# Performance work log

Measured on AMD Instinct MI355X. Metric: run time of the kernel, lower is better.

## Reference

```python
"""Hybrid decoder trunk: DEPTH post-norm (DeepNorm) layers, each a single mixer sub-layer with
parallel head groups: forgetting attention (FoX), chunkwise retention (RetNet) and stick-breaking
attention, all reading the same residual-stream input through one combined input projection,
each branch gated by SiLU(gate), concatenated over head groups into one output projection.

Inputs:
  x           (BATCH, SEQ, D_MODEL)
  w_in        (DEPTH, D_MODEL, 4*D_MIX + N_FOX_HEADS)   columns: [q | k | v | gate | forget-gate logits]
  b_fgate     (DEPTH, N_FOX_HEADS)
  ret_gn_gain (DEPTH, D_RET)
  w_out       (DEPTH, D_MIX, D_MODEL)
  ln_gain     (DEPTH, D_MODEL)
  ln_bias     (DEPTH, D_MODEL)
Output: (BATCH, SEQ, D_MODEL)
"""
import jax, jax.numpy as jnp
from jax import lax

D_MODEL = 1024
BATCH = 16
SEQ = 2048
DEPTH = 2

HEAD_DIM = 64
N_FOX_HEADS = 6
N_RET_HEADS = 6
N_SB_HEADS = 4
N_HEADS = N_FOX_HEADS + N_RET_HEADS + N_SB_HEADS
D_MIX = N_HEADS * HEAD_DIM
D_RET = N_RET_HEADS * HEAD_DIM
Q_BLOCK = 128
RET_CHUNK = 128
ROPE_BASE = 10000.0
LN_EPS = 1e-5
GN_EPS = 1e-5
DEEPNORM_ALPHA = (2 * DEPTH) ** 0.25
DEEPNORM_BETA = (8 * DEPTH) ** -0.25
FGATE_BIAS_MEAN = 3.0


def _layernorm(x, gain, bias):
    xf = x.astype(jnp.float32)
    mu = jnp.mean(xf, axis=-1, keepdims=True)
    var = jnp.mean(jnp.square(xf - mu), axis=-1, keepdims=True)
    return ((xf - mu) * lax.rsqrt(var + LN_EPS) * gain + bias).astype(x.dtype)


def _rotary(t, pos):
    half = t.shape[-1] // 2
    inv_freq = 1.0 / (ROPE_BASE ** (jnp.arange(half, dtype=jnp.float32) / half))
    ang = pos[:, None] * inv_freq[None, :]
    cos, sin = jnp.cos(ang), jnp.sin(ang)
    t1, t2 = t[..., :half], t[..., half:]
    return jnp.concatenate([t1 * cos - t2 * sin, t1 * sin + t2 * cos], axis=-1)


def _to_blocks(t, n_blocks, block):
    B, H = t.shape[0], t.shape[1]
    t = t.reshape((B, H, n_blocks, block) + t.shape[3:])
    return jnp.moveaxis(t, 2, 0)


def _from_blocks(o):
    nb, B, H, blk, d = o.shape
    return o.transpose(1, 0, 3, 2, 4).reshape(B, nb * blk, H * d)


def _fox_attention(q, k, v, c):
    B, H, S, d = q.shape
    nb = S // Q_BLOCK
    scale = d ** -0.5
    k_pos = jnp.arange(S)

    def block(args):
        qi, ci, i = args
        q_pos = i * Q_BLOCK + jnp.arange(Q_BLOCK)
        s = jnp.einsum('bhqd,bhkd->bhqk', qi, k).astype(jnp.float32) * scale
        s = s + ci[..., None] - c[:, :, None, :]
        s = jnp.where(k_pos[None, :] <= q_pos[:, None], s, -jnp.inf)
        p = jax.nn.softmax(s, axis=-1)
        return jnp.einsum('bhqk,bhkd->bhqd', p.astype(v.dtype), v)

    o = lax.map(block, (_to_blocks(q, nb, Q_BLOCK), _to_blocks(c, nb, Q_BLOCK), jnp.arange(nb)))
    return _from_blocks(o)


def _stick_breaking(q, k, v):
    B, H, S, d = q.shape
    nb = S // Q_BLOCK
    scale = d ** -0.5
    k_pos = jnp.arange(S)

    def block(args):
        qi, i = args
        q_pos = i * Q_BLOCK + jnp.arange(Q_BLOCK)
        z = jnp.einsum('bhqd,bhkd->bhqk', qi, k).astype(jnp.float32) * scale
        strict = k_pos[None, :] < q_pos[:, None]
        log_rem = jnp.where(strict, jax.nn.log_sigmoid(-z), 0.0)
        tail = lax.cumsum(log_rem, axis=3, reverse=True) - log_rem
        log_a = jax.nn.log_sigmoid(z) + tail
        a = jnp.where(strict, jnp.exp(log_a), 0.0)
        return jnp.einsum('bhqk,bhkd->bhqd', a.astype(v.dtype), v)

    o = lax.map(block, (_to_blocks(q, nb, Q_BLOCK), jnp.arange(nb)))
    return _from_blocks(o)


def _retention(q, k, v, gn_gain):
    B, H, S, d = q.shape
    C = RET_CHUNK
    nc = S // C
    pos = jnp.arange(S, dtype=jnp.float32)
    q = _rotary(q, pos)
    k = _rotary(k, pos) * (d ** -0.5)
    log_g = jnp.log(1.0 - 2.0 ** (-5.0 - jnp.arange(H, dtype=jnp.float32)))
    idx = jnp.arange(C, dtype=jnp.float32)
    diff = idx[:, None] - idx[None, :]
    intra_decay = jnp.where(diff >= 0, jnp.exp(jnp.maximum(diff, 0.0)[None] * log_g[:, None, None]), 0.0)
    query_decay = jnp.exp((idx[None, :] + 1.0) * log_g[:, None])
    key_decay = jnp.exp((C - 1.0 - idx[None, :]) * log_g[:, None])
    chunk_decay = jnp.exp(C * log_g)

    def step(state, inp):
        qc, kc, vc = inp
        scores = jnp.einsum('bhnd,bhmd->bhnm', qc, kc) * intra_decay
        o = jnp.einsum('bhnm,bhmv->bhnv', scores, vc)
        o = o + jnp.einsum('bhnd,bhdv->bhnv', qc, state) * query_decay[:, :, None]
        new_state = chunk_decay[:, None, None] * state + jnp.einsum(
            'bhmd,bhmv->bhdv', kc * key_decay[:, :, None], vc)
        return new_state, o

    state0 = jnp.zeros((B, H, d, d), jnp.float32)
    _, o = lax.scan(step, state0, (_to_blocks(q, nc, C), _to_blocks(k, nc, C), _to_blocks(v, nc, C)))
    o = o.transpose(1, 0, 3, 2, 4)
    o = o.reshape(B, S, H, d)
    mu = jnp.mean(o, axis=-1, keepdims=True)
    var = jnp.mean(jnp.square(o - mu), axis=-1, keepdims=True)
    o = (o - mu) * lax.rsqrt(var + GN_EPS) * gn_gain.astype(jnp.float32).reshape(H, d)
    return o.reshape(B, S, H * d)


def _hybrid_layer(x, w_in, b_fgate, gn_gain, w_out, ln_gain, ln_bias):
    B, S, _ = x.shape
    proj = jnp.einsum('bsd,de->bse', x, w_in)
    q = proj[..., :D_MIX]
    k = proj[..., D_MIX:2 * D_MIX]
    v = proj[..., 2 * D_MIX:3 * D_MIX]
    gate = proj[..., 3 * D_MIX:4 * D_MIX]
    f_logit = (proj[..., 4 * D_MIX:] + b_fgate).astype(jnp.float32)

    def heads(t):
        return t.reshape(B, S, N_HEADS, HEAD_DIM).transpose(0, 2, 1, 3)

    q, k, v = heads(q), heads(k), heads(v)
    f0, f1 = 0, N_FOX_HEADS
    r0, r1 = N_FOX_HEADS, N_FOX_HEADS + N_RET_HEADS

    c = lax.cumsum(jax.nn.log_sigmoid(f_logit), axis=1).transpose(0, 2, 1)
    o_fox = _fox_attention(q[:, f0:f1], k[:, f0:f1], v[:, f0:f1], c)
    o_ret = _retention(q[:, r0:r1].astype(jnp.float32), k[:, r0:r1].astype(jnp.float32),
                       v[:, r0:r1].astype(jnp.float32), gn_gain).astype(x.dtype)
    o_sb = _stick_breaking(q[:, r1:], k[:, r1:], v[:, r1:])

    y = jnp.concatenate([o_fox.astype(x.dtype), o_ret, o_sb.astype(x.dtype)], axis=-1) * jax.nn.silu(gate)
    out = jnp.einsum('bse,ed->bsd', y, w_out)
    return _layernorm(DEEPNORM_ALPHA * x + out, ln_gain, ln_bias)


def setup_inputs(seed: int = 0) -> dict:
    key = jax.random.key(seed)
    ks = jax.random.split(key, 10)
    std_in = D_MODEL ** -0.5
    x = jax.random.normal(ks[0], (BATCH, SEQ, D_MODEL), jnp.float32)
    w_qk = jax.random.normal(ks[1], (DEPTH, D_MODEL, 2 * D_MIX), jnp.float32) * std_in
    w_v = jax.random.normal(ks[2], (DEPTH, D_MODEL, D_MIX), jnp.float32) * (std_in * DEEPNORM_BETA)
    w_g = jax.random.normal(ks[3], (DEPTH, D_MODEL, D_MIX), jnp.float32) * std_in
    w_f = jax.random.normal(ks[4], (DEPTH, D_MODEL, N_FOX_HEADS), jnp.float32) * std_in
    w_in = jnp.concatenate([w_qk, w_v, w_g, w_f], axis=-1)
    b_fgate = FGATE_BIAS_MEAN + jax.random.normal(ks[5], (DEPTH, N_FOX_HEADS), jnp.float32)
    ret_gn_gain = 1.0 + 0.02 * jax.random.normal(ks[6], (DEPTH, D_RET), jnp.float32)
    w_out = jax.random.normal(ks[7], (DEPTH, D_MIX, D_MODEL), jnp.float32) * (D_MIX ** -0.5 * DEEPNORM_BETA)
    ln_gain = 1.0 + 0.02 * jax.random.normal(ks[8], (DEPTH, D_MODEL), jnp.float32)
    ln_bias = 0.02 * jax.random.normal(ks[9], (DEPTH, D_MODEL), jnp.float32)
    return {'x': x, 'w_in': w_in, 'b_fgate': b_fgate, 'ret_gn_gain': ret_gn_gain,
            'w_out': w_out, 'ln_gain': ln_gain, 'ln_bias': ln_bias}


def reference(x, w_in, b_fgate, ret_gn_gain, w_out, ln_gain, ln_bias):
    for layer in range(DEPTH):
        x = _hybrid_layer(x, w_in[layer], b_fgate[layer], ret_gn_gain[layer],
                          w_out[layer], ln_gain[layer], ln_bias[layer])
    return x
```

## Files before the change

### kernel.hip

```cpp
#include <hip/hip_runtime.h>
#include <hip/hip_cooperative_groups.h>
#include <cstdio>
#include <cstdint>
#include <cmath>
namespace cg = cooperative_groups;
namespace pg8 {
#define PG8_LAS __attribute__((address_space(3)))
typedef unsigned short bf16_t;
typedef short bf16x8 __attribute__((ext_vector_type(8)));
typedef float f32x4 __attribute__((ext_vector_type(4)));
typedef unsigned u32x4 __attribute__((ext_vector_type(4)));
constexpr int BM = 256, BK = 64, HALF = 128, HTB = HALF * BK * 2  , STAGE_BYTES = 8 * HTB, NXCD = 8, WGM = 8;

__host__ __device__ __forceinline__ int lds_byte(int r, int c) { const int st = (r >> 4) * 2 + (c >> 5), rr = r & 15, cc = c & 31, ob = rr * 64 + cc * 2; return st * 1024 + (ob ^ (((ob >> 9) & 1) << 5)); }
__host__ __device__ __forceinline__ void stage_rc(int b, int& R, int& C) { const int st = b / 1024, sb = b % 1024, swz = sb ^ (((sb >> 9) & 1) << 5); R = (st >> 1) * 16 + swz / 64; C = (st & 1) * 32 + (swz % 64) / 2; }
__host__ __device__ __forceinline__ int perm32(int rho) { const int n = rho >> 4, i = rho & 15; return 8 * (i >> 2) + 4 * n + (i & 3); }

struct Unit { int pm, pn; };
struct Gemm { const bf16_t* A; const bf16_t* Bt; int M, N, K; };

struct StaticOrder {
    int nM, nN, nwg, G, c;
    __host__ __device__ void init(int M, int N, int G_, int c_) { nM = M / BM; nN = N / BM; nwg = nM * nN; G = G_; c = c_; }
    __host__ __device__ bool next(int i, Unit& u) const {
// ... 137 lines not shown
        PG8_WAIT_V(2); PG8_BAR;
        PG8_STAGE(PG8_SB(1, 0), cB + kstep, voffB); PG8_STAGE(PG8_SA(1, 0), cA + kstep, voffA); PG8_STAGE(PG8_SB(1, 1), cB + hstep + kstep, voffB);
        PG8_WAIT_V(6); PG8_BAR;
    } else {
        PG8_STAGE(PG8_SB(0, 0), cB, voffB); PG8_STAGE(PG8_SA(0, 0), cA, voffA); PG8_STAGE(PG8_SB(0, 1), cB + hstep, voffB); PG8_STAGE(PG8_SA(0, 1), cA + hstep, voffA);
        if (wr == 1) PG8_BAR;
        PG8_WAIT_V(4); PG8_BAR;
        PG8_STAGE(PG8_SB(1, 0), cB + kstep, voffB); PG8_STAGE(PG8_SA(1, 0), cA + kstep, voffA); PG8_STAGE(PG8_SB(1, 1), cB + hstep + kstep, voffB);
        PG8_WAIT_V(6); PG8_BAR;
    }
    for (;;) {
        const bool has_next = S.next(ui + 1, nxt);
        const char* nA = has_next ? (const char*)g.A + (size_t)nxt.pm * tstep : cA; const char* nB = has_next ? (const char*)g.Bt + (size_t)nxt.pn * tstep : cB;
        for (int t = 0; t < nt; t += 2) {
            const bool last = (t == nt - 2);
            const char* a1 = cA + (size_t)(t + 1) * kstep;
            const char* a2 = last ? nA : cA + (size_t)(t + 2) * kstep; const char* b2 = last ? nB : cB + (size_t)(t + 2) * kstep;
            const char* a3 = a2 + kstep; const char* b3 = b2 + kstep;
            if (last && has_next) S.a_ready(nxt);
            if constexpr (SP2) {
            PG8_LDB(B0, 0, 0); PG8_LDB(B1, 0, 1); PG8_SCHED; PG8_LDA(At, 0, 0); PG8_STAGE(PG8_SA(1, 1), a1 + hstep, voffA);
            PG8_WAIT_V(8); PG8_WAIT_L(0); PG8_BAR; PG8_MMA(0, 0, At, B0); PG8_MMA(0, 1, At, B1); PG8_BAR; PG8_SCHED;
            PG8_LDA(At, 0, 1); PG8_STAGE(PG8_SB(0, 0), b2, voffB); PG8_STAGE(PG8_SB(0, 1), b2 + hstep, voffB); PG8_STAGE(PG8_SA(0, 0), a2, voffA);
            PG8_WAIT_V(8); PG8_WAIT_L(0); PG8_BAR; PG8_MMA(1, 0, At, B0); PG8_MMA(1, 1, At, B1); PG8_BAR; PG8_SCHED;
            PG8_LDB(B0, 1, 0); PG8_LDB(B1, 1, 1); PG8_SCHED; PG8_LDA(At, 1, 0); PG8_STAGE(PG8_SA(0, 1), a2 + hstep, voffA);
            PG8_WAIT_V(8); PG8_WAIT_L(0); PG8_BAR; PG8_MMA(0, 0, At, B0); PG8_MMA(0, 1, At, B1); PG8_BAR; PG8_SCHED;
            PG8_LDA(At, 1, 1); PG8_STAGE(PG8_SB(1, 0), b3, voffB); PG8_STAGE(PG8_SB(1, 1), b3 + hstep, voffB); PG8_STAGE(PG8_SA(1, 0), a3, voffA);
            PG8_WAIT_V(8); PG8_WAIT_L(0); PG8_BAR; PG8_MMA(1, 0, At, B0); PG8_MMA(1, 1, At, B1); PG8_BAR; PG8_SCHED;
            } else {
            PG8_LDB(B0, 0, 0); PG8_SCHED; PG8_LDA(At, 0, 0); PG8_STAGE(PG8_SA(1, 1), a1 + hstep, voffA);
            PG8_WAIT_L(8); PG8_BAR; PG8_WAIT_L(0); PG8_MMA(0, 0, At, B0); PG8_BAR; PG8_SCHED;
            PG8_LDB(B1, 0, 1); PG8_STAGE(PG8_SB(0, 0), b2, voffB);
            PG8_BAR; PG8_WAIT_L(0); PG8_MMA(0, 1, At, B1); PG8_BAR;
            PG8_LDA(At, 0, 1); PG8_STAGE(PG8_SA(0, 0), a2, voffA);
            PG8_BAR; PG8_WAIT_L(0); PG8_MMA(1, 0, At, B0); PG8_BAR; PG8_SCHED;
            PG8_STAGE(PG8_SB(0, 1), b2 + hstep, voffB);
            PG8_WAIT_V(6); PG8_BAR; PG8_MMA(1, 1, At, B1); PG8_BAR;
            PG8_LDB(B0, 1, 0); PG8_SCHED; PG8_LDA(At, 1, 0); PG8_STAGE(PG8_SA(0, 1), a2 + hstep, voffA);
            PG8_WAIT_L(8); PG8_BAR; PG8_WAIT_L(0); PG8_MMA(0, 0, At, B0); PG8_BAR; PG8_SCHED;
            PG8_LDB(B1, 1, 1); PG8_STAGE(PG8_SB(1, 0), b3, voffB);
            PG8_BAR; PG8_WAIT_L(0); PG8_MMA(0, 1, At, B1); PG8_BAR;
            PG8_LDA(At, 1, 1); PG8_STAGE(PG8_SA(1, 0), a3, voffA);
            PG8_BAR; PG8_WAIT_L(0); PG8_MMA(1, 0, At, B0); PG8_BAR; PG8_SCHED;
            PG8_STAGE(PG8_SB(1, 1), b3 + hstep, voffB);
            PG8_WAIT_V(6); PG8_BAR; PG8_MMA(1, 1, At, B1); PG8_BAR;
            }
        }
        if constexpr (ALIGN_EPI) { if (wr == 0) PG8_BAR; }
        if constexpr (!Epi::AFTER_DRAIN) { E(acc, cur, wr, wc, fr, fq); S.done(cur); }
        if (!has_next) break;
#pragma unroll
        for (int a = 0; a < 2; ++a)
#pragma unroll
            for (int b = 0; b < 2; ++b)
#pragma unroll
                for (int m = 0; m < 4; ++m)
#pragma unroll
                    for (int n = 0; n < 2; ++n) acc[a][b][m][n] = (f32x4){0.f, 0.f, 0.f, 0.f};
        cur = nxt; cA = nA; cB = nB; ++ui;
        if constexpr (ALIGN_EPI) { if (wr == 1) PG8_BAR; }
    }
    PG8_WAIT_V(0);
    if constexpr (!ALIGN_EPI) { if (wr == 0) PG8_BAR; }
    PG8_BAR;
    if constexpr (Epi::AFTER_DRAIN) { E.fused(acc, cur, wr, wc, fr, fq, lds, wid, lane); S.done(cur); }
#undef PG8_SA
#undef PG8_SB
#undef PG8_STAGE
#undef PG8_LDA
#undef PG8_LDB
#undef PG8_MMA
#undef PG8_WAIT_V
#undef PG8_WAIT_L
#undef PG8_BAR
#undef PG8_SCHED
}
}

#ifndef MIX_MASK
#define MIX_MASK 7
#endif
#define NAIVE_MIX (MIX_MASK != 7)
constexpr int NB = 16, SEQ = 2048, DM = 1024, MTOK = NB * SEQ, NQ = 4096, DIN = 4102, NL = 2;
constexpr int HF = 6, HR = 6, HS = 4, HD = 64;
constexpr float LN_EPS = 1e-5f, GN_EPS = 1e-5f;
constexpr float DN_ALPHA = 1.4142135623730951f;
constexpr float LOG2E = 1.4426950408889634f;
typedef unsigned short bf16_t;
typedef float f32x4 __attribute__((ext_vector_type(4)));
typedef unsigned u32x4 __attribute__((ext_vector_type(4)));
typedef unsigned u32x2 __attribute__((ext_vector_type(2)));

constexpr size_t MiB = 1u << 20;
constexpr size_t WS_QKVG = 0;
constexpr size_t WS_Y    = 256 * MiB;
constexpr size_t WS_XB   = 320 * MiB;
constexpr size_t WS_WIN  = 384 * MiB;
constexpr size_t WS_WOUT = 400 * MiB;
constexpr size_t WS_FLOG = 404 * MiB;
constexpr size_t WS_C    = 405 * MiB;
constexpr size_t WS_ROPE = 406 * MiB;
constexpr size_t WS_CTR  = 407 * MiB;
constexpr size_t WS_END  = 408 * MiB;

constexpr int LDS_BYTES = 147456;

struct Params {
    const float *x, *w_in, *b_fgate, *gn_gain, *w_out, *ln_gain, *ln_bias;
    float* out; unsigned char* ws;
    int ph_lo, ph_hi;
};

__device__ __forceinline__ unsigned f2bf(float f) { unsigned u = __builtin_bit_cast(unsigned, f); return (u + 0x7fffu + ((u >> 16) & 1u)) >> 16; }
__device__ __forceinline__ unsigned pk2(float lo, float hi) { return f2bf(lo) | (f2bf(hi) << 16); }
__device__ __forceinline__ float bflo(unsigned u) { return __builtin_bit_cast(float, u << 16); }
__device__ __forceinline__ float bfhi(unsigned u) { return __builtin_bit_cast(float, u & 0xffff0000u); }
__device__ __forceinline__ float wave_sum(float v) {
#pragma unroll
    for (int o = 1; o < 64; o <<= 1) v += __shfl_xor(v, o);
    return v;
}
__device__ __forceinline__ float logsig_acc(float z) { return fminf(z, 0.f) - log1pf(expf(-fabsf(z))); }

__device__ __forceinline__ int rowmap_in(int n) {
    const bool r = (n >= 384 && n < 768) || (n >= 1408 && n < 1792); const int d = n & 63; return r ? (n & ~63) + ((d & 31) << 1) + (d >> 5) : n;
}
template <bool MAP> __device__ __forceinline__ void transpose_item(const float* W, int ldw, int K, bf16_t* WT, float* scr, int kb, int nb, int lane) {
    const int k0 = 64 * kb, n0 = 32 * nb;
#pragma unroll 8
    for (int i = 0; i < 32; ++i) { const int kk = 2 * i + (lane >> 5); scr[kk * 33 + (lane & 31)] = W[(size_t)(k0 + kk) * ldw + n0 + (lane & 31)]; }
    __builtin_amdgcn_wave_barrier(); asm volatile("s_waitcnt lgkmcnt(0)" ::: "memory");
    const int c = lane & 7;
#pragma unroll
    for (int j = 0; j < 4; ++j) { const int n = (lane >> 3) + 8 * j; const float* s = scr + (8 * c) * 33 + n;
        u32x4 o; o.x = pk2(s[0 * 33], s[1 * 33]); o.y = pk2(s[2 * 33], s[3 * 33]); o.z = pk2(s[4 * 33], s[5 * 33]); o.w = pk2(s[6 * 33], s[7 * 33]);
        const int nr = MAP ? rowmap_in(n0 + n) : (n0 + n); *(u32x4*)(WT + (size_t)nr * K + k0 + 8 * c) = o; }
    __builtin_amdgcn_wave_barrier(); asm volatile("s_waitcnt lgkmcnt(0)" ::: "memory");
}

__device__ __forceinline__ void stage_wf(const Params& P, int l, float* wfs) {
    for (int i = threadIdx.x; i < 6 * 1024; i += 512) { const int k = i / 6, h = i % 6; wfs[h * 1024 + k] = P.w_in[((size_t)l * DM + k) * DIN + NQ + h]; }
}
__device__ __forceinline__ void row_emit(const f32x4 (&v)[4], bf16_t* xbrow, const float* wfs, float* flogrow, int lane) {
#pragma unroll
    for (int j = 0; j < 4; ++j) { u32x2 o; o.x = pk2(v[j].x, v[j].y); o.y = pk2(v[j].z, v[j].w); ((u32x2*)xbrow)[lane + 64 * j] = o; }
    float a0 = 0.f, a1 = 0.f, a2 = 0.f, a3 = 0.f, a4 = 0.f, a5 = 0.f;
#pragma unroll
    for (int j = 0; j < 4; ++j) {
        const float* wp = wfs + 4 * lane + 256 * j;
        f32x4 w;
        w = *(const f32x4*)(wp);          a0 += v[j].x * w.x + v[j].y * w.y + v[j].z * w.z + v[j].w * w.w;
        w = *(const f32x4*)(wp + 1024);   a1 += v[j].x * w.x + v[j].y * w.y + v[j].z * w.z + v[j].w * w.w;
        w = *(const f32x4*)(wp + 2048);   a2 += v[j].x * w.x + v[j].y * w.y + v[j].z * w.z + v[j].w * w.w;
        w = *(const f32x4*)(wp + 3072);   a3 += v[j].x * w.x + v[j].y * w.y + v[j].z * w.z + v[j].w * w.w;
        w = *(const f32x4*)(wp + 4096);   a4 += v[j].x * w.x + v[j].y * w.y + v[j].z * w.z + v[j].w * w.w;
        w = *(const f32x4*)(wp + 5120);   a5 += v[j].x * w.x + v[j].y * w.y + v[j].z * w.z + v[j].w * w.w;
    }
    a0 = wave_sum(a0); a1 = wave_sum(a1); a2 = wave_sum(a2); a3 = wave_sum(a3); a4 = wave_sum(a4); a5 = wave_sum(a5);
    float r = a0; if (lane == 1) r = a1; if (lane == 2) r = a2; if (lane == 3) r = a3; if (lane == 4) r = a4; if (lane == 5) r = a5;
    if (lane < 6) flogrow[lane] = r;
}

__device__ __forceinline__ void phase0(const Params& P, unsigned char* lds) {
    int tid = threadIdx.x; asm volatile("" : "+v"(tid));
    const int lane = tid & 63, wave = tid >> 6;
    const int gw = blockIdx.x * 8 + wave, NGW = gridDim.x * 8;
    unsigned char* ws = P.ws;
    if (blockIdx.x == 0 && tid < 64) ((unsigned*)(ws + WS_CTR))[tid] = 0u;
    float* scr = (float*)lds + wave * (64 * 33);
    float* wfs = (float*)(lds + 8 * 64 * 33 * 4);
    stage_wf(P, 0, wfs);
    constexpr int I_IN = (DM / 64) * (NQ / 32), I_OUT = (DM / 64) * (DM / 32);
    for (int it = gw; it < NL * (I_IN + I_OUT); it += NGW) {
        int r = it; const int l = r / (I_IN + I_OUT); r -= l * (I_IN + I_OUT);
        if (r < I_IN) transpose_item<true>(P.w_in + (size_t)l * DM * DIN, DIN, DM, (bf16_t*)(ws + WS_WIN) + (size_t)l * NQ * DM, scr, r / (NQ / 32), r % (NQ / 32), lane);
        else { r -= I_IN; transpose_item<false>(P.w_out + (size_t)l * DM * DM, DM, DM, (bf16_t*)(ws + WS_WOUT) + (size_t)l * DM * DM, scr, r / (DM / 32), r % (DM / 32), lane); }
    }
    for (int i = blockIdx.x * 512 + tid; i < SEQ * 32; i += gridDim.x * 512) {
        const int pos = i >> 5, f = i & 31; const float invf = (float)(1.0 / exp2((double)f * (13.287712379549449 / 32.0))); const float ang = (float)pos * invf;
        const double t = (double)ang * 0.15915494309189535; const float fr = (float)(t - floor(t));
        ((float*)(ws + WS_ROPE))[i] = __builtin_amdgcn_cosf(fr); ((float*)(ws + WS_ROPE))[SEQ * 32 + i] = __builtin_amdgcn_sinf(fr);
    }
    __syncthreads();
    for (int m = gw; m < MTOK; m += NGW) {
        const f32x4* xr = (const f32x4*)(P.x + (size_t)m * DM) + lane; f32x4 v[4];
#pragma unroll
        for (int j = 0; j < 4; ++j) v[j] = xr[64 * j];
        row_emit(v, (bf16_t*)(ws + WS_XB) + (size_t)m * DM, wfs, (float*)(ws + WS_FLOG) + (size_t)m * 8, lane);
    }
    __syncthreads();
}

__device__ __forceinline__ void fgate_cumsum(const Params& P, int l) {
    int tid = threadIdx.x; asm volatile("" : "+v"(tid));
    const int lane = tid & 63, wave = tid >> 6;
    const int gw = blockIdx.x * 8 + wave;
    if (gw >= NB * HF) return;
    const int b = gw / HF, h = gw % HF; const float bias = P.b_fgate[l * HF + h];
    const float* fl = (const float*)(P.ws + WS_FLOG) + ((size_t)b * SEQ + lane * 32) * 8 + h;
    float vals[32]; float run = 0.f;
#pragma unroll
    for (int i = 0; i < 32; ++i) { run += logsig_acc(fl[i * 8] + bias); vals[i] = run; }
    float incl = run;
#pragma unroll
    for (int o = 1; o < 64; o <<= 1) { const float t = __shfl_up(incl, o); if (lane >= o) incl += t; }
    const float excl = incl - run;
    float* c = (float*)(P.ws + WS_C) + ((size_t)(b * HF + h)) * SEQ + lane * 32;
#pragma unroll
    for (int i = 0; i < 32; ++i) c[i] = vals[i] + excl;
}

__device__ __forceinline__ void load_row64(const bf16_t* p, float (&f)[64]) {
    const u32x4* q = (const u32x4*)p;
#pragma unroll
    for (int i = 0; i < 8; ++i) { const u32x4 u = q[i];
        f[8 * i + 0] = bflo(u.x); f[8 * i + 1] = bfhi(u.x); f[8 * i + 2] = bflo(u.y); f[8 * i + 3] = bfhi(u.y);
        f[8 * i + 4] = bflo(u.z); f[8 * i + 5] = bfhi(u.z); f[8 * i + 6] = bflo(u.w); f[8 * i + 7] = bfhi(u.w); }
}
__device__ __forceinline__ void unpack8(const u32x4 u, float (&f)[8]) {
    f[0] = bflo(u.x); f[1] = bfhi(u.x); f[2] = bflo(u.y); f[3] = bfhi(u.y); f[4] = bflo(u.z); f[5] = bfhi(u.z); f[6] = bflo(u.w); f[7] = bfhi(u.w);
}
__device__ __forceinline__ float dot64(const float (&q)[64], const bf16_t* krow) {
    float dot = 0.f;
#pragma unroll
    for (int i = 0; i < 8; ++i) { float k[8]; unpack8(((const u32x4*)krow)[i], k);
#pragma unroll
        for (int e = 0; e < 8; ++e) dot += q[8 * i + e] * k[e]; }
    return dot;
}
__device__ __forceinline__ void axpy64(float (&o)[32], float f, float p, const bf16_t* vrow) {
#pragma unroll
    for (int i = 0; i < 4; ++i) { float v[8]; unpack8(((const u32x4*)vrow)[i], v);
#pragma unroll
        for (int e = 0; e < 8; ++e) o[8 * i + e] = o[8 * i + e] * f + p * v[e]; }
}
__device__ __forceinline__ void naive_mixers(const Params& P, int l) {
    const bf16_t* qkvg = (const bf16_t*)(P.ws + WS_QKVG);
    const float* cc = (const float*)(P.ws + WS_C);
    bf16_t* Y = (bf16_t*)(P.ws + WS_Y);
    for (int it = blockIdx.x * 512 + threadIdx.x; it < NB * 16 * SEQ * 2; it += gridDim.x * 512) {
        const int dh = it & 1, t = (it >> 1) % SEQ, hh = (it / (SEQ * 2)) % 16, b = it / (SEQ * 32);
        { const int ty = hh < HF ? 1 : (hh < HF + HR ? 2 : 4); if (MIX_MASK & ty) continue; }
        const bf16_t* base = qkvg + (size_t)b * SEQ * NQ + hh * 64;
        float q[64], o[32];
        load_row64(base + (size_t)t * NQ, q);
#pragma unroll
        for (int d = 0; d < 32; ++d) o[d] = 0.f;
        if (hh < HF) {
            const float* c = cc + (size_t)(b * HF + hh) * SEQ; const float ct = c[t];
            float m = -INFINITY, lsum = 0.f;
            for (int s = 0; s <= t; ++s) {
                const float sc = dot64(q, base + (size_t)s * NQ + 1024) * 0.125f + ct - c[s];
                const float mn = fmaxf(m, sc), f = expf(m - mn), p = expf(sc - mn);
                lsum = lsum * f + p; m = mn;
                axpy64(o, f, p, base + (size_t)s * NQ + 2048 + dh * 32);
            }
            const float inv = 1.f / lsum;
#pragma unroll
            for (int d = 0; d < 32; ++d) o[d] *= inv;
        } else if (hh < HF + HR) {
            const int hr = hh - HF; const float lg = logf(1.f - exp2f(-5.f - (float)hr));
            for (int s = 0; s <= t; ++s) {
                const float w = dot64(q, base + (size_t)s * NQ + 1024) * expf((float)(t - s) * lg);
                axpy64(o, 1.f, w, base + (size_t)s * NQ + 2048 + dh * 32);
            }
            float mu = 0.f;
#pragma unroll
            for (int d = 0; d < 32; ++d) mu += o[d];
            float var = 0.f;
            mu = (mu + __shfl_xor(mu, 1)) * (1.f / 64.f);
#pragma unroll
            for (int d = 0; d < 32; ++d) { o[d] -= mu; var += o[d] * o[d]; }
            var += __shfl_xor(var, 1);
            const float rs = rsqrtf(var * (1.f / 64.f) + GN_EPS); const float* gg = P.gn_gain + l * (HR * 64) + hr * 64 + dh * 32;
#pragma unroll
            for (int d = 0; d < 32; ++d) o[d] = o[d] * rs * gg[d];
        } else {
            float R = 0.f;
            for (int s = t - 1; s >= 0; --s) {
                const float z = dot64(q, base + (size_t)s * NQ + 1024) * 0.125f, ls = logsig_acc(z), a = expf(ls + R); R += ls - z;
                axpy64(o, 1.f, a, base + (size_t)s * NQ + 2048 + dh * 32);
            }
        }
        const bf16_t* gr = base + (size_t)t * NQ + 3072 + dh * 32;
        bf16_t* yr = Y + ((size_t)b * SEQ + t) * DM + hh * 64 + dh * 32;
#pragma unroll
        for (int i = 0; i < 4; ++i) { float g[8], gt[8]; unpack8(((const u32x4*)gr)[i], gt);
#pragma unroll
            for (int e = 0; e < 8; ++e) g[e] = o[8 * i + e] * gt[e] / (1.f + expf(-gt[e]));
            u32x4 w; w.x = pk2(g[0], g[1]); w.y = pk2(g[2], g[3]); w.z = pk2(g[4], g[5]); w.w = pk2(g[6], g[7]); ((u32x4*)yr)[i] = w; }
    }
}

typedef short bf16x8 __attribute__((ext_vector_type(8)));
typedef short s16x4 __attribute__((ext_vector_type(4)));
typedef float f32x16 __attribute__((ext_vector_type(16)));
typedef float f32x2_t __attribute__((ext_vector_type(2)));
typedef __bf16 bf16x2_t __attribute__((ext_vector_type(2)));
__device__ __forceinline__ unsigned cvtpk(float lo, float hi) { f32x2_t v = {lo, hi}; bf16x2_t b = __builtin_convertvector(v, bf16x2_t); return __builtin_bit_cast(unsigned, b); }
#define PACK8(P, B) __builtin_bit_cast(bf16x8, (u32x4){cvtpk(P[B], P[B + 1]), cvtpk(P[B + 2], P[B + 3]), cvtpk(P[B + 4], P[B + 5]), cvtpk(P[B + 6], P[B + 7])})
#define MFMA32(a, b, c) __builtin_amdgcn_mfma_f32_32x32x16_bf16((a), (b), (c), 0, 0, 0)
__device__ __forceinline__ int crow(int r, int hi) { return (r & 3) + 8 * (r >> 2) + 4 * hi; }
constexpr int KP = 72, VP = 68, SP = 68;
constexpr int L_K = 0, L_V = L_K + 2 * 64 * KP * 2, L_C2 = L_V + 2 * 64 * VP * 2, L_WSF = L_C2 + SEQ * 4, L_STG = L_WSF + 8 * 64 * 4, L_FLG = L_STG + 8 * 32 * SP * 4, L_QW = L_FLG + 64, L_MIX_END = L_QW + 16;
static_assert(L_MIX_END <= LDS_BYTES, "mixer LDS map");
constexpr float C2S = 0.125f * 1.4426950408889634f;
constexpr float SB_CUT = -160.f;

template <int MODE> __device__ __forceinline__ void attn_unit(const Params& P, int l, int b, int hh, int qb, unsigned char* lds) {
    int tid = threadIdx.x; asm volatile("" : "+v"(tid));
    const int lane = tid & 63, wave = __builtin_amdgcn_readfirstlane(tid >> 6), r32 = lane & 31, hi = lane >> 5;
    const bf16_t* base = (const bf16_t*)(P.ws + WS_QKVG) + (size_t)b * SEQ * NQ + hh * 64;
    const int q0 = qb * 256, qw0 = q0 + wave * 32, t = qw0 + r32;
    bf16_t* Ks = (bf16_t*)(lds + L_K); bf16_t* Vt = (bf16_t*)(lds + L_V); float* c2s = (float*)(lds + L_C2);
    float* wsf = (float*)(lds + L_WSF) + wave * 64; float* stg = (float*)(lds + L_STG) + wave * (32 * SP);
    const int NT = 4 * (qb + 1);
    __syncthreads();
    float ct2 = 0.f, lg2 = 0.f;
    if (MODE == 0) {
        const float* cg_ = (const float*)(P.ws + WS_C) + (size_t)(b * HF + hh) * SEQ;
        for (int i = tid; i < q0 + 256; i += 512) c2s[i] = cg_[i] * LOG2E;
        ct2 = cg_[t] * LOG2E;
    }
    if (MODE == 2) lg2 = log2f(1.f - exp2f(-5.f - (float)(hh - HF)));
    bf16x8 qf[4];
#pragma unroll
    for (int d0 = 0; d0 < 4; ++d0) qf[d0] = *(const bf16x8*)(base + (size_t)t * NQ + d0 * 16 + hi * 8);
    const int lk_key = tid >> 3, lk_ch = tid & 7, lv_key = tid & 63, lv_ch = tid >> 6;
    const bf16_t* kg = base + 1024 + (size_t)lk_key * NQ + lk_ch * 8;
    const bf16_t* vg = base + 2048 + (size_t)lv_key * NQ + lv_ch * 8;
    const int kt0 = (MODE == 1) ? NT - 1 : 0, kstep = (MODE == 1) ? -1 : 1;
    u32x4 kreg = *(const u32x4*)(kg + (size_t)kt0 * 64 * NQ), vreg = *(const u32x4*)(vg + (size_t)kt0 * 64 * NQ);
    f32x16 o0, o1;
#pragma unroll
    for (int r = 0; r < 16; ++r) { o0[r] = 0.f; o1[r] = 0.f; }
    float m = -INFINITY, lsum = 0.f, R = 0.f;
    bool wdone = false;
    volatile int* flg = (volatile int*)(lds + L_FLG);
    for (int it = 0; it < NT; ++it) {
        const int kt = kt0 + kstep * it;
        if (MODE == 1) { if (lane == 0) flg[(it & 1) * 8 + wave] = wdone ? 1 : 0; }
        bf16_t* Kb = Ks + (it & 1) * (64 * KP); bf16_t* Vb = Vt + (it & 1) * (64 * VP);
        *(u32x4*)(Kb + lk_key * KP + lk_ch * 8) = kreg;
        { bf16_t* vd = Vb + (lv_ch * 8) * VP + lv_key;
          vd[0 * VP] = (bf16_t)(vreg.x & 0xffffu); vd[1 * VP] = (bf16_t)(vreg.x >> 16); vd[2 * VP] = (bf16_t)(vreg.y & 0xffffu); vd[3 * VP] = (bf16_t)(vreg.y >> 16);
          vd[4 * VP] = (bf16_t)(vreg.z & 0xffffu); vd[5 * VP] = (bf16_t)(vreg.z >> 16); vd[6 * VP] = (bf16_t)(vreg.w & 0xffffu); vd[7 * VP] = (bf16_t)(vreg.w >> 16); }
        __syncthreads();
        if (MODE == 1) { int alld = 1;
#pragma unroll
            for (int w = 0; w < 8; ++w) alld &= flg[(it & 1) * 8 + w];
            if (alld) break; }
        if (it + 1 < NT) { kreg = *(const u32x4*)(kg + (size_t)(kt + kstep) * 64 * NQ); vreg = *(const u32x4*)(vg + (size_t)(kt + kstep) * 64 * NQ); }
        if (64 * kt <= qw0 + 31 && !(MODE == 1 && wdone)) {
            f32x16 p0, p1;
#pragma unroll
            for (int r = 0; r < 16; ++r) { p0[r] = 0.f; p1[r] = 0.f; }
#pragma unroll
            for (int d0 = 0; d0 < 4; ++d0) {
                const bf16x8 ka = *(const bf16x8*)(Kb + r32 * KP + d0 * 16 + hi * 8), kb2 = *(const bf16x8*)(Kb + (32 + r32) * KP + d0 * 16 + hi * 8);
                p0 = MFMA32(ka, qf[d0], p0); p1 = MFMA32(kb2, qf[d0], p1);
            }
            const int key0 = 64 * kt + 4 * hi;
            if (MODE == 0) {
                const float* cs = c2s + key0;
#pragma unroll
                for (int g = 0; g < 4; ++g) { const f32x4 ca = *(const f32x4*)(cs + 8 * g), cb = *(const f32x4*)(cs + 32 + 8 * g);
#pragma unroll
                    for (int j = 0; j < 4; ++j) { p0[4 * g + j] = p0[4 * g + j] * C2S + (ct2 - ca[j]); p1[4 * g + j] = p1[4 * g + j] * C2S + (ct2 - cb[j]); } }
                if (64 * kt + 63 > qw0) {
#pragma unroll
                    for (int r = 0; r < 16; ++r) { const int key = key0 + (r & 3) + 8 * (r >> 2); if (key > t) p0[r] = -INFINITY; if (key + 32 > t) p1[r] = -INFINITY; }
                }
                float mx = fmaxf(p0[0], p1[0]);
#pragma unroll
                for (int r = 1; r < 16; ++r) mx = fmaxf(mx, fmaxf(p0[r], p1[r]));
                mx = fmaxf(mx, __shfl_xor(mx, 32));
                const float mn = fmaxf(m, mx), alpha = __builtin_amdgcn_exp2f(m - mn);
                float ps = 0.f;
#pragma unroll
                for (int r = 0; r < 16; ++r) { p0[r] = __builtin_amdgcn_exp2f(p0[r] - mn); p1[r] = __builtin_amdgcn_exp2f(p1[r] - mn); ps += p0[r] + p1[r]; }
                lsum = lsum * alpha + ps; m = mn;
                if (__any(alpha != 1.f)) {
                    if (hi == 0) wsf[r32] = alpha;
                    __builtin_amdgcn_wave_barrier();
#pragma unroll
                    for (int g = 0; g < 4; ++g) { const f32x4 a = *(const f32x4*)(wsf + 8 * g + 4 * hi);
#pragma unroll
                        for (int j = 0; j < 4; ++j) { o0[4 * g + j] *= a[j]; o1[4 * g + j] *= a[j]; } }
                    __builtin_amdgcn_wave_barrier();
                }
            } else if (MODE == 1) {
                const bool diag = (64 * kt + 63 >= qw0);
#pragma unroll
                for (int r = 0; r < 16; ++r) { p0[r] *= C2S; p1[r] *= C2S; }
                if (diag) {
#pragma unroll
                    for (int r = 0; r < 16; ++r) { const int key = key0 + (r & 3) + 8 * (r >> 2); if (key >= t) p0[r] = -1e30f; if (key + 32 >= t) p1[r] = -1e30f; }
                }
                float lr[32];
#pragma unroll
                for (int r = 0; r < 16; ++r) {
                    const float za = p0[r], zb = p1[r];
                    const float spa = __builtin_amdgcn_logf(1.f + __builtin_amdgcn_exp2f(-fabsf(za))), spb = __builtin_amdgcn_logf(1.f + __builtin_amdgcn_exp2f(-fabsf(zb)));
                    lr[r] = (fminf(za, 0.f) - spa) - za; lr[16 + r] = (fminf(zb, 0.f) - spb) - zb;
                }
                float SI[9]; SI[8] = 0.f;
#pragma unroll
                for (int i = 7; i >= 0; --i) SI[i] = SI[i + 1] + ((lr[4 * i] + lr[4 * i + 1]) + (lr[4 * i + 2] + lr[4 * i + 3]));
                float E[8];
#pragma unroll
                for (int i = 0; i < 8; ++i) { const float snd = hi ? SI[i] : SI[i + 1]; E[i] = SI[i + 1] + __shfl_xor(snd, 32); }
                const float T = SI[0] + __shfl_xor(SI[0], 32);
#pragma unroll
                for (int i = 0; i < 8; ++i) {
                    const float bs = R + E[i];
                    const float w2 = lr[4 * i + 3], w1 = w2 + lr[4 * i + 2], w0 = w1 + lr[4 * i + 1];
                    if (i < 4) { p0[4 * i + 3] = __builtin_amdgcn_exp2f(p0[4 * i + 3] + lr[4 * i + 3] + bs); p0[4 * i + 2] = __builtin_amdgcn_exp2f(p0[4 * i + 2] + lr[4 * i + 2] + bs + w2);
                                 p0[4 * i + 1] = __builtin_amdgcn_exp2f(p0[4 * i + 1] + lr[4 * i + 1] + bs + w1); p0[4 * i + 0] = __builtin_amdgcn_exp2f(p0[4 * i + 0] + lr[4 * i + 0] + bs + w0); }
                    else { const int q = 4 * (i - 4);
                                 p1[q + 3] = __builtin_amdgcn_exp2f(p1[q + 3] + lr[4 * i + 3] + bs); p1[q + 2] = __builtin_amdgcn_exp2f(p1[q + 2] + lr[4 * i + 2] + bs + w2);
                                 p1[q + 1] = __builtin_amdgcn_exp2f(p1[q + 1] + lr[4 * i + 1] + bs + w1); p1[q + 0] = __builtin_amdgcn_exp2f(p1[q + 0] + lr[4 * i + 0] + bs + w0); }
                }
                R += T;
                wdone = __all(R < SB_CUT);
            } else {
                const bool diag = (64 * kt + 63 > qw0);
#pragma unroll
                for (int r = 0; r < 16; ++r) { const int key = key0 + (r & 3) + 8 * (r >> 2);
                    p0[r] *= __builtin_amdgcn_exp2f((float)(t - key) * lg2); p1[r] *= __builtin_amdgcn_exp2f((float)(t - key - 32) * lg2);
                    if (diag) { if (key > t) p0[r] = 0.f; if (key + 32 > t) p1[r] = 0.f; } }
            }
#pragma unroll
            for (int blk = 0; blk < 2; ++blk)
#pragma unroll
                for (int s = 0; s < 2; ++s) {
                    const bf16x8 pf = blk ? PACK8(p1, 8 * s) : PACK8(p0, 8 * s);
                    const bf16_t* vp = Vb + r32 * VP + blk * 32 + 16 * s + 4 * hi;
                    const s16x4 a0 = *(const s16x4*)(vp), a1 = *(const s16x4*)(vp + 8), b0 = *(const s16x4*)(vp + 32 * VP), b1 = *(const s16x4*)(vp + 32 * VP + 8);
                    o0 = MFMA32(pf, __builtin_shufflevector(a0, a1, 0, 1, 2, 3, 4, 5, 6, 7), o0);
                    o1 = MFMA32(pf, __builtin_shufflevector(b0, b1, 0, 1, 2, 3, 4, 5, 6, 7), o1);
                }
        }
    }
    if (MODE == 0) {
        lsum += __shfl_xor(lsum, 32);
        if (hi == 0) wsf[r32] = 1.f / lsum;
        __builtin_amdgcn_wave_barrier();
    }
#pragma unroll
    for (int g = 0; g < 4; ++g) {
        f32x4 a = {1.f, 1.f, 1.f, 1.f};
        if (MODE == 0) a = *(const f32x4*)(wsf + 8 * g + 4 * hi);
#pragma unroll
        for (int j = 0; j < 4; ++j) { const int row = 8 * g + 4 * hi + j; stg[row * SP + r32] = o0[4 * g + j] * a[j]; stg[row * SP + 32 + r32] = o1[4 * g + j] * a[j]; }
    }
    __builtin_amdgcn_wave_barrier();
    bf16_t* Y = (bf16_t*)(P.ws + WS_Y) + ((size_t)b * SEQ + qw0) * DM + hh * 64;
    const float* gg = P.gn_gain + l * (HR * 64) + (MODE == 2 ? (hh - HF) * 64 : 0);
#pragma unroll
    for (int i = 0; i < 8; ++i) {
        const int row = i * 4 + (lane >> 4), ch = lane & 15;
        f32x4 ov = *(const f32x4*)(stg + row * SP + ch * 4);
        if (MODE == 2) {
            float s = (ov[0] + ov[1]) + (ov[2] + ov[3]);
            s += __shfl_xor(s, 1); s += __shfl_xor(s, 2); s += __shfl_xor(s, 4); s += __shfl_xor(s, 8);
            const float mu = s * (1.f / 64.f); ov = ov - mu;
            float v2 = (ov[0] * ov[0] + ov[1] * ov[1]) + (ov[2] * ov[2] + ov[3] * ov[3]);
            v2 += __shfl_xor(v2, 1); v2 += __shfl_xor(v2, 2); v2 += __shfl_xor(v2, 4); v2 += __shfl_xor(v2, 8);
            const float rs = rsqrtf(v2 * (1.f / 64.f) + GN_EPS); const f32x4 gv = *(const f32x4*)(gg + ch * 4);
            ov = ov * rs * gv;
        }
        const u32x2 gt = *(const u32x2*)(base + (size_t)(qw0 + row) * NQ + 3072 + ch * 4);
        const float g0 = bflo(gt.x), g1 = bfhi(gt.x), g2 = bflo(gt.y), g3 = bfhi(gt.y);
        u32x2 w; w.x = cvtpk(ov[0] * g0 / (1.f + __expf(-g0)), ov[1] * g1 / (1.f + __expf(-g1))); w.y = cvtpk(ov[2] * g2 / (1.f + __expf(-g2)), ov[3] * g3 / (1.f + __expf(-g3)));
        *(u32x2*)(Y + (size_t)row * DM + ch * 4) = w;
    }
}

#ifndef MIX_MASK
#define MIX_MASK 7
#endif
__device__ __forceinline__ void mixer_phase(const Params& P, int l, unsigned char* lds) {
    unsigned* ctr = (unsigned*)(P.ws + WS_CTR) + 16 * l;
    volatile int* qw = (volatile int*)(lds + L_QW);
    for (;;) {
        __syncthreads();
        if (threadIdx.x == 0) qw[0] = (int)atomicAdd(ctr, 1u);
        __syncthreads();
        const int u = qw[0];
        if (u >= 8 * 256) break;
        const int qb = 7 - u / 256, idx = u % 256;
        if (idx < 96) { if (MIX_MASK & 1) attn_unit<0>(P, l, idx / 6, idx % 6, qb, lds); }
        else if (idx < 192) { if (MIX_MASK & 2) attn_unit<2>(P, l, (idx - 96) / 6, HF + (idx - 96) % 6, qb, lds); }
        else { if (MIX_MASK & 4) attn_unit<1>(P, l, (idx - 192) / 4, HF + HR + (idx - 192) % 4, qb, lds); }
    }
    __syncthreads();
}

__device__ __forceinline__ void phase4(const Params& P, int l, unsigned char* lds) {
    int tid = threadIdx.x; asm volatile("" : "+v"(tid));
    const int lane = tid & 63, wave = tid >> 6;
    const int gw = blockIdx.x * 8 + wave, NGW = gridDim.x * 8;
    float* wfs = (float*)lds;
    if (l + 1 < NL) { stage_wf(P, l + 1, wfs); }
    __syncthreads();
    const float* gp = P.ln_gain + l * DM; const float* bp = P.ln_bias + l * DM;
    f32x4 g[4], bb[4];
#pragma unroll
    for (int j = 0; j < 4; ++j) { g[j] = ((const f32x4*)gp)[lane + 64 * j]; bb[j] = ((const f32x4*)bp)[lane + 64 * j]; }
    for (int m = gw; m < MTOK; m += NGW) {
        f32x4* xr = (f32x4*)(P.out + (size_t)m * DM) + lane; f32x4 v[4]; float s = 0.f;
#pragma unroll
        for (int j = 0; j < 4; ++j) { v[j] = xr[64 * j]; s += (v[j].x + v[j].y) + (v[j].z + v[j].w); }
        const float mean = wave_sum(s) * (1.f / DM); float s2 = 0.f;
#pragma unroll
        for (int j = 0; j < 4; ++j) { v[j] = v[j] - mean; s2 += (v[j].x * v[j].x + v[j].y * v[j].y) + (v[j].z * v[j].z + v[j].w * v[j].w); }
        const float rstd = rsqrtf(wave_sum(s2) * (1.f / DM) + LN_EPS);
#pragma unroll
        for (int j = 0; j < 4; ++j) { v[j] = v[j] * rstd * g[j] + bb[j]; xr[64 * j] = v[j]; }
        if (l + 1 < NL) row_emit(v, (bf16_t*)(P.ws + WS_XB) + (size_t)m * DM, wfs, (float*)(P.ws + WS_FLOG) + (size_t)m * 8, lane);
    }
    __syncthreads();
}

#if NAIVE_MIX
__global__ void __launch_bounds__(512) naive_mix_kernel(Params P, int l) { naive_mixers(P, l); }
#endif
__global__ void __launch_bounds__(512) hybrid_fwd(Params P) {
    extern __shared__ __attribute__((aligned(16))) unsigned char lds[];
    cg::grid_group grid = cg::this_grid();
    unsigned char* ws = P.ws;
    const int lo = P.ph_lo, hi = P.ph_hi;
#define RUN(k) (lo <= (k) && (k) < hi)
#define SEAM(k) do { if (RUN(k) && RUN((k) + 1)) grid.sync(); } while (0)
    if (RUN(0)) phase0(P, lds);
    SEAM(0);
#pragma unroll
    for (int l = 0; l < NL; ++l) {
        if (RUN(1 + 4 * l)) {
          fgate_cumsum(P, l);
          pg8::Gemm g{(const bf16_t*)(ws + WS_XB), (const bf16_t*)(ws + WS_WIN) + (size_t)l * NQ * DM, MTOK, NQ, DM};
          pg8::StaticOrder S; S.init(MTOK, NQ, (int)gridDim.x, (int)blockIdx.x);
          pg8::EpiInProj E{(bf16_t*)(ws + WS_QKVG), (const float*)(ws + WS_ROPE)};
          pg8::gemm_phase<pg8::EpiInProj, pg8::StaticOrder, true, true>((PG8_LAS unsigned char*)lds, g, S, E); }
        SEAM(1 + 4 * l);
        if (RUN(2 + 4 * l)) mixer_phase(P, l, lds);
        SEAM(2 + 4 * l);
        if (RUN(3 + 4 * l)) {
          pg8::Gemm g{(const bf16_t*)(ws + WS_Y), (const bf16_t*)(ws + WS_WOUT) + (size_t)l * DM * DM, MTOK, DM, DM};
          pg8::StaticOrder S; S.init(MTOK, DM, (int)gridDim.x, (int)blockIdx.x);
          pg8::EpiResid E{l == 0 ? P.x : P.out, P.out, DM, DN_ALPHA};
          pg8::gemm_phase<pg8::EpiResid, pg8::StaticOrder, true, true>((PG8_LAS unsigned char*)lds, g, S, E); }
        SEAM(3 + 4 * l);
        if (RUN(4 + 4 * l)) phase4(P, l, lds);
        SEAM(4 + 4 * l);
    }
#undef RUN
#undef SEAM
}

extern "C" void kernel_launch(void* const* d_in, const int* in_sizes, int n_in, void* d_out, int out_size, void* d_ws, size_t ws_size, hipStream_t stream) {
    static int grid_blocks = 0;
    if (grid_blocks == 0) {
        if (n_in != 7 || out_size != MTOK * DM || ws_size < WS_END) { fprintf(stderr, "kernel_launch: unexpected shapes (n_in %d out %d ws %zu)\n", n_in, out_size, ws_size); grid_blocks = -1; return; }
        int dev = 0, cus = 0, per_cu = 0;
        (void)hipGetDevice(&dev);
        (void)hipDeviceGetAttribute(&cus, hipDeviceAttributeMultiprocessorCount, dev);
        if (hipFuncSetAttribute((const void*)hybrid_fwd, hipFuncAttributeMaxDynamicSharedMemorySize, LDS_BYTES) != hipSuccess) { fprintf(stderr, "kernel_launch: hipFuncSetAttribute failed\n"); grid_blocks = -1; return; }
        if (hipOccupancyMaxActiveBlocksPerMultiprocessor(&per_cu, (const void*)hybrid_fwd, 512, LDS_BYTES) != hipSuccess || per_cu < 1) { fprintf(stderr, "kernel_launch: occupancy query failed (%d)\n", per_cu); per_cu = 1; (void)hipGetLastError(); }
        grid_blocks = cus * per_cu;
    }
    if (grid_blocks < 0) return;
    Params p{};
    p.x = (const float*)d_in[0]; p.w_in = (const float*)d_in[1]; p.b_fgate = (const float*)d_in[2]; p.gn_gain = (const float*)d_in[3];
    p.w_out = (const float*)d_in[4]; p.ln_gain = (const float*)d_in[5]; p.ln_bias = (const float*)d_in[6];
    p.out = (float*)d_out; p.ws = (unsigned char*)d_ws;
#if NAIVE_MIX
    const int cuts[4] = {0, 3, 7, 9};
    for (int i = 0; i < 3; ++i) {
        p.ph_lo = cuts[i]; p.ph_hi = cuts[i + 1];
        void* args[] = {&p};
        hipError_t e = hipLaunchCooperativeKernel((const void*)hybrid_fwd, dim3(grid_blocks), dim3(512), args, LDS_BYTES, stream);
        if (e != hipSuccess) fprintf(stderr, "cooperative launch failed: %s (grid %d)\n", hipGetErrorString(e), grid_blocks);
        if (i < 2) hipLaunchKernelGGL(naive_mix_kernel, dim3(grid_blocks), dim3(512), 0, stream, p, i);
    }
#else
    p.ph_lo = 0; p.ph_hi = 9;
    void* args[] = {&p};
    hipError_t e = hipLaunchCooperativeKernel((const void*)hybrid_fwd, dim3(grid_blocks), dim3(512), args, LDS_BYTES, stream);
    if (e != hipSuccess) fprintf(stderr, "cooperative launch failed: %s (grid %d)\n", hipGetErrorString(e), grid_blocks);
#endif
}
```

Before: 1.722 ms.

## Compute retention with chunkwise recurrent state instead of full causal scan

The retention branch now runs one unit per (batch, head) and iterates over all 8 query blocks. Each block attends only to its own diagonal 256-key chunk and adds the cross-chunk contribution from a 64x64 decayed state kept in LDS and updated with MFMA. This replaces the quadratic per-block key scan with linear work. The cost is longer sequential units that can load-balance poorly against the scheduler, extra LDS, and state held in bf16. Probe-only macros for repeating phases were also added.

```diff
diff --git a/kernel.hip b/kernel.hip
--- a/kernel.hip
+++ b/kernel.hip
@@ -463,38 +463,64 @@
 #define MFMA32(a, b, c) __builtin_amdgcn_mfma_f32_32x32x16_bf16((a), (b), (c), 0, 0, 0)
 __device__ __forceinline__ int crow(int r, int hi) { return (r & 3) + 8 * (r >> 2) + 4 * hi; }
 constexpr int KP = 72, VP = 68, SP = 68;
-constexpr int L_K = 0, L_V = L_K + 2 * 64 * KP * 2, L_C2 = L_V + 2 * 64 * VP * 2, L_WSF = L_C2 + SEQ * 4, L_STG = L_WSF + 8 * 64 * 4, L_FLG = L_STG + 8 * 32 * SP * 4, L_QW = L_FLG + 64, L_MIX_END = L_QW + 16;
+constexpr int L_K = 0, L_V = L_K + 2 * 64 * KP * 2, L_C2 = L_V + 2 * 64 * VP * 2, L_WSF = L_C2 + SEQ * 4, L_STG = L_WSF + 8 * 64 * 4, L_FLG = L_STG + 8 * 32 * SP * 4, L_QW = L_FLG + 64, L_KT = L_QW + 16, L_ST = L_KT + 2 * 64 * KP * 2, L_MIX_END = L_ST + 64 * KP * 2;
 static_assert(L_MIX_END <= LDS_BYTES, "mixer LDS map");
 constexpr float C2S = 0.125f * 1.4426950408889634f;
 constexpr float SB_CUT = -160.f;
 
-template <int MODE> __device__ __forceinline__ void attn_unit(const Params& P, int l, int b, int hh, int qb, unsigned char* lds) {
+template <int MODE> __device__ __forceinline__ void attn_unit(const Params& P, int l, int b, int hh, int qb_arg, unsigned char* lds) {
     int tid = threadIdx.x; asm volatile("" : "+v"(tid));
     const int lane = tid & 63, wave = __builtin_amdgcn_readfirstlane(tid >> 6), r32 = lane & 31, hi = lane >> 5;
     const bf16_t* base = (const bf16_t*)(P.ws + WS_QKVG) + (size_t)b * SEQ * NQ + hh * 64;
+    bf16_t* Ks = (bf16_t*)(lds + L_K); bf16_t* Vt = (bf16_t*)(lds + L_V); float* c2s = (float*)(lds + L_C2);
+    bf16_t* Ktt = (bf16_t*)(lds + L_KT); bf16_t* St = (bf16_t*)(lds + L_ST);
+    float* wsf = (float*)(lds + L_WSF) + wave * 64; float* stg = (float*)(lds + L_STG) + wave * (32 * SP);
+    const float lg2 = (MODE == 2) ? log2f(1.f - exp2f(-5.f - (float)(hh - HF))) : 0.f;
+    f32x16 sacc;
+#pragma unroll
+    for (int r = 0; r < 16; ++r) sacc[r] = 0.f;
+  for (int qb = (MODE == 2 ? 0 : qb_arg); qb <= (MODE == 2 ? 7 : qb_arg); ++qb) {
     const int q0 = qb * 256, qw0 = q0 + wave * 32, t = qw0 + r32;
-    bf16_t* Ks = (bf16_t*)(lds + L_K); bf16_t* Vt = (bf16_t*)(lds + L_V); float* c2s = (float*)(lds + L_C2);
-    float* wsf = (float*)(lds + L_WSF) + wave * 64; float* stg = (float*)(lds + L_STG) + wave * (32 * SP);
-    const int NT = 4 * (qb + 1);
+    const int NT = (MODE == 2) ? 4 : 4 * (qb + 1);
     __syncthreads();
-    float ct2 = 0.f, lg2 = 0.f;
+    float ct2 = 0.f;
     if (MODE == 0) {
         const float* cg_ = (const float*)(P.ws + WS_C) + (size_t)(b * HF + hh) * SEQ;
         for (int i = tid; i < q0 + 256; i += 512) c2s[i] = cg_[i] * LOG2E;
         ct2 = cg_[t] * LOG2E;
     }
-    if (MODE == 2) lg2 = log2f(1.f - exp2f(-5.f - (float)(hh - HF)));
     bf16x8 qf[4];
 #pragma unroll
     for (int d0 = 0; d0 < 4; ++d0) qf[d0] = *(const bf16x8*)(base + (size_t)t * NQ + d0 * 16 + hi * 8);
     const int lk_key = tid >> 3, lk_ch = tid & 7, lv_key = tid & 63, lv_ch = tid >> 6;
     const bf16_t* kg = base + 1024 + (size_t)lk_key * NQ + lk_ch * 8;
     const bf16_t* vg = base + 2048 + (size_t)lv_key * NQ + lv_ch * 8;
-    const int kt0 = (MODE == 1) ? NT - 1 : 0, kstep = (MODE == 1) ? -1 : 1;
-    u32x4 kreg = *(const u32x4*)(kg + (size_t)kt0 * 64 * NQ), vreg = *(const u32x4*)(vg + (size_t)kt0 * 64 * NQ);
+    const int kt0 = (MODE == 1) ? NT - 1 : (MODE == 2 ? 4 * qb : 0), kstep = (MODE == 1) ? -1 : 1;
+    const bf16_t* kg2 = base + 1024 + (size_t)lv_key * NQ + lv_ch * 8;
+    u32x4 kreg = *(const u32x4*)(kg + (size_t)kt0 * 64 * NQ), vreg = *(const u32x4*)(vg + (size_t)kt0 * 64 * NQ), kreg2 = {0u, 0u, 0u, 0u};
+    if (MODE == 2) kreg2 = *(const u32x4*)(kg2 + (size_t)kt0 * 64 * NQ);
     f32x16 o0, o1;
 #pragma unroll
     for (int r = 0; r < 16; ++r) { o0[r] = 0.f; o1[r] = 0.f; }
+    if (MODE == 2) {
+        if (qb > 0) {
+#pragma unroll
+            for (int d0 = 0; d0 < 4; ++d0) {
+                const bf16x8 s0 = *(const bf16x8*)(St + r32 * KP + d0 * 16 + hi * 8), s1 = *(const bf16x8*)(St + (32 + r32) * KP + d0 * 16 + hi * 8);
+                o0 = MFMA32(qf[d0], s0, o0); o1 = MFMA32(qf[d0], s1, o1);
+            }
+            if (hi == 0) wsf[r32] = __builtin_amdgcn_exp2f((float)(t - q0) * lg2);
+            __builtin_amdgcn_wave_barrier();
+#pragma unroll
+            for (int g = 0; g < 4; ++g) { const f32x4 a = *(const f32x4*)(wsf + 8 * g + 4 * hi);
+#pragma unroll
+                for (int j = 0; j < 4; ++j) { o0[4 * g + j] *= a[j]; o1[4 * g + j] *= a[j]; } }
+            __builtin_amdgcn_wave_barrier();
+            if (wave < 4) { const float gC = __builtin_amdgcn_exp2f(256.f * lg2);
+#pragma unroll
+                for (int r = 0; r < 16; ++r) sacc[r] *= gC; }
+        }
+    }
     float m = -INFINITY, lsum = 0.f, R = 0.f;
     bool wdone = false;
     volatile int* flg = (volatile int*)(lds + L_FLG);
@@ -506,12 +532,19 @@
         { bf16_t* vd = Vb + (lv_ch * 8) * VP + lv_key;
           vd[0 * VP] = (bf16_t)(vreg.x & 0xffffu); vd[1 * VP] = (bf16_t)(vreg.x >> 16); vd[2 * VP] = (bf16_t)(vreg.y & 0xffffu); vd[3 * VP] = (bf16_t)(vreg.y >> 16);
           vd[4 * VP] = (bf16_t)(vreg.z & 0xffffu); vd[5 * VP] = (bf16_t)(vreg.z >> 16); vd[6 * VP] = (bf16_t)(vreg.w & 0xffffu); vd[7 * VP] = (bf16_t)(vreg.w >> 16); }
+        if (MODE == 2) {
+            bf16_t* kd = Ktt + (it & 1) * (64 * KP) + (lv_ch * 8) * KP + lv_key;
+            const float f = __builtin_amdgcn_exp2f((float)(q0 + 256 - (64 * kt + lv_key)) * lg2);
+            kd[0 * KP] = (bf16_t)f2bf(bflo(kreg2.x) * f); kd[1 * KP] = (bf16_t)f2bf(bfhi(kreg2.x) * f); kd[2 * KP] = (bf16_t)f2bf(bflo(kreg2.y) * f); kd[3 * KP] = (bf16_t)f2bf(bfhi(kreg2.y) * f);
+            kd[4 * KP] = (bf16_t)f2bf(bflo(kreg2.z) * f); kd[5 * KP] = (bf16_t)f2bf(bfhi(kreg2.z) * f); kd[6 * KP] = (bf16_t)f2bf(bflo(kreg2.w) * f); kd[7 * KP] = (bf16_t)f2bf(bfhi(kreg2.w) * f);
+        }
         __syncthreads();
         if (MODE == 1) { int alld = 1;
 #pragma unroll
             for (int w = 0; w < 8; ++w) alld &= flg[(it & 1) * 8 + w];
             if (alld) break; }
-        if (it + 1 < NT) { kreg = *(const u32x4*)(kg + (size_t)(kt + kstep) * 64 * NQ); vreg = *(const u32x4*)(vg + (size_t)(kt + kstep) * 64 * NQ); }
+        if (it + 1 < NT) { kreg = *(const u32x4*)(kg + (size_t)(kt + kstep) * 64 * NQ); vreg = *(const u32x4*)(vg + (size_t)(kt + kstep) * 64 * NQ);
+            if (MODE == 2) kreg2 = *(const u32x4*)(kg2 + (size_t)(kt + kstep) * 64 * NQ); }
         if (64 * kt <= qw0 + 31 && !(MODE == 1 && wdone)) {
             f32x16 p0, p1;
 #pragma unroll
@@ -602,6 +635,16 @@
                     o1 = MFMA32(pf, __builtin_shufflevector(b0, b1, 0, 1, 2, 3, 4, 5, 6, 7), o1);
                 }
         }
+        if (MODE == 2 && wave < 4) {
+            const bf16_t* Ktb = Ktt + (it & 1) * (64 * KP) + (32 * (wave & 1) + r32) * KP + hi * 8;
+            const bf16_t* Vtb = Vb + (32 * (wave >> 1) + r32) * VP + hi * 8;
+#pragma unroll
+            for (int ks = 0; ks < 4; ++ks) {
+                const bf16x8 ka = *(const bf16x8*)(Ktb + 16 * ks);
+                const s16x4 v0 = *(const s16x4*)(Vtb + 16 * ks), v1 = *(const s16x4*)(Vtb + 16 * ks + 4);
+                sacc = MFMA32(ka, __builtin_shufflevector(v0, v1, 0, 1, 2, 3, 4, 5, 6, 7), sacc);
+            }
+        }
     }
     if (MODE == 0) {
         lsum += __shfl_xor(lsum, 32);
@@ -636,24 +679,27 @@
         u32x2 w; w.x = cvtpk(ov[0] * g0 / (1.f + __expf(-g0)), ov[1] * g1 / (1.f + __expf(-g1))); w.y = cvtpk(ov[2] * g2 / (1.f + __expf(-g2)), ov[3] * g3 / (1.f + __expf(-g3)));
         *(u32x2*)(Y + (size_t)row * DM + ch * 4) = w;
     }
-}
-
-#ifndef MIX_MASK
-#define MIX_MASK 7
-#endif
-__device__ __forceinline__ void mixer_phase(const Params& P, int l, unsigned char* lds) {
-    unsigned* ctr = (unsigned*)(P.ws + WS_CTR) + 16 * l;
+    if (MODE == 2 && wave < 4 && qb < 7) {
+        bf16_t* sp = St + (32 * (wave >> 1) + r32) * KP + 32 * (wave & 1) + 4 * hi;
+#pragma unroll
+        for (int g = 0; g < 4; ++g) { u32x2 w; w.x = cvtpk(sacc[4 * g], sacc[4 * g + 1]); w.y = cvtpk(sacc[4 * g + 2], sacc[4 * g + 3]); *(u32x2*)(sp + 8 * g) = w; }
+    }
+  }
+}
+
+__device__ __forceinline__ void mixer_phase(const Params& P, int l, unsigned char* lds, int slot) {
+    unsigned* ctr = (unsigned*)(P.ws + WS_CTR) + 16 * slot;
     volatile int* qw = (volatile int*)(lds + L_QW);
     for (;;) {
         __syncthreads();
         if (threadIdx.x == 0) qw[0] = (int)atomicAdd(ctr, 1u);
         __syncthreads();
         const int u = qw[0];
-        if (u >= 8 * 256) break;
-        const int qb = 7 - u / 256, idx = u % 256;
-        if (idx < 96) { if (MIX_MASK & 1) attn_unit<0>(P, l, idx / 6, idx % 6, qb, lds); }
-        else if (idx < 192) { if (MIX_MASK & 2) attn_unit<2>(P, l, (idx - 96) / 6, HF + (idx - 96) % 6, qb, lds); }
-        else { if (MIX_MASK & 4) attn_unit<1>(P, l, (idx - 192) / 4, HF + HR + (idx - 192) % 4, qb, lds); }
+        if (u >= 96 + 8 * 160) break;
+        if (u < 96) { if (MIX_MASK & 2) attn_unit<2>(P, l, u / 6, HF + u % 6, 0, lds); }
+        else { const int v = u - 96, qb = 7 - v / 160, idx = v % 160;
+            if (idx < 96) { if (MIX_MASK & 1) attn_unit<0>(P, l, idx / 6, idx % 6, qb, lds); }
+            else { if (MIX_MASK & 4) attn_unit<1>(P, l, (idx - 96) / 4, HF + HR + (idx - 96) % 4, qb, lds); } }
     }
     __syncthreads();
 }
@@ -703,9 +749,17 @@
           pg8::Gemm g{(const bf16_t*)(ws + WS_XB), (const bf16_t*)(ws + WS_WIN) + (size_t)l * NQ * DM, MTOK, NQ, DM};
           pg8::StaticOrder S; S.init(MTOK, NQ, (int)gridDim.x, (int)blockIdx.x);
           pg8::EpiInProj E{(bf16_t*)(ws + WS_QKVG), (const float*)(ws + WS_ROPE)};
-          pg8::gemm_phase<pg8::EpiInProj, pg8::StaticOrder, true, true>((PG8_LAS unsigned char*)lds, g, S, E); }
+          pg8::gemm_phase<pg8::EpiInProj, pg8::StaticOrder, true, true>((PG8_LAS unsigned char*)lds, g, S, E);
+#ifdef PROBE_GEMM2
+          grid.sync(); pg8::gemm_phase<pg8::EpiInProj, pg8::StaticOrder, true, true>((PG8_LAS unsigned char*)lds, g, S, E);
+#endif
+        }
         SEAM(1 + 4 * l);
-        if (RUN(2 + 4 * l)) mixer_phase(P, l, lds);
+        if (RUN(2 + 4 * l)) { mixer_phase(P, l, lds, l);
+#ifdef PROBE_MIX2
+            grid.sync(); mixer_phase(P, l, lds, 2 + l);
+#endif
+        }
         SEAM(2 + 4 * l);
         if (RUN(3 + 4 * l)) {
           pg8::Gemm g{(const bf16_t*)(ws + WS_Y), (const bf16_t*)(ws + WS_WOUT) + (size_t)l * DM * DM, MTOK, DM, DM};
```

New measurement: 1.563 ms. 9.2% less time.
